# Optimization experiments

Measured on AMD Instinct MI355X. Metric: run time of the kernel, lower is better.

## Reference

```python
"""Hybrid bidirectional encoder trunk (DEPTH layers) applied to two request batches with shared weights.

Each layer: x += W_out[ concat( NA_heads(h), SWA_heads(h) ) ], h = RMSNorm(x), where one combined
input projection produces q/k/v for both head groups:
  * head group A: 2-D neighbourhood attention over the (ROWS x GRID_W) token grid, window
    min(8,ROWS) x 16 clamped at borders, learned per-head 2-D relative position bias;
  * head group B: bidirectional sliding-window grouped-query attention (|i-j| <= 128) with rotary
    positions and a learned per-head sink logit, computed in banded 128-token blocks;
then x += W_down[ relu(RMSNorm(x) W_up)^2 ]. A final RMSNorm is applied.

Inputs:  x_prompt (BATCH, SEQ, D_MODEL), x_sample (DEC_BATCH, DEC_SEQ, D_MODEL), stacked weights.
Outputs: (y_prompt (BATCH, SEQ, D_MODEL), y_sample (DEC_BATCH, DEC_SEQ, D_MODEL)).
"""
import jax, jax.numpy as jnp
from jax import lax
import numpy as np

D_MODEL = 1024
BATCH = 2
SEQ = 8192
DEPTH = 4
DEC_BATCH = 2
DEC_SEQ = 16384

HEAD_DIM = 64
NA_HEADS = 8
SWA_HEADS = 8
SWA_KV_HEADS = 2
NA_WIDTH = NA_HEADS * HEAD_DIM
SWA_WIDTH = SWA_HEADS * HEAD_DIM
SWA_KV_WIDTH = SWA_KV_HEADS * HEAD_DIM
MIX_WIDTH = NA_WIDTH + SWA_WIDTH
IN_WIDTH = 3 * NA_WIDTH + SWA_WIDTH + 2 * SWA_KV_WIDTH
D_FF = 4 * D_MODEL
GRID_W = 64
NA_ROWS_MAX = 8
NA_COLS = 16
WINDOW = 128
BLOCK = 128
ROPE_THETA = 10000.0
EPS = 1e-5
NEG = -1e30


def rms_norm(x, g):
    xf = x.astype(jnp.float32)
    y = xf * lax.rsqrt(jnp.mean(xf * xf, axis=-1, keepdims=True) + EPS)
    return (y * g.astype(jnp.float32)).astype(x.dtype)


def rope(x):
    s = x.shape[1]
    half = HEAD_DIM // 2
    inv = ROPE_THETA ** (-jnp.arange(half, dtype=jnp.float32) / half)
    ang = jnp.arange(s, dtype=jnp.float32)[:, None] * inv[None, :]
    cos = jnp.cos(ang)[None, :, None, :]
    sin = jnp.sin(ang)[None, :, None, :]
    xf = x.astype(jnp.float32)
    x1, x2 = xf[..., :half], xf[..., half:]
    return jnp.concatenate([x1 * cos - x2 * sin, x2 * cos + x1 * sin], axis=-1).astype(x.dtype)


def neighbourhood_attention(q, k, v, rpb):
    b, s, h, dh = q.shape
    rows = s // GRID_W
    wr = min(NA_ROWS_MAX, rows)
    wc = NA_COLS
    qg = q.reshape(b, rows, GRID_W, h, dh)
    kg = k.reshape(b, rows, GRID_W, h, dh)
    vg = v.reshape(b, rows, GRID_W, h, dh)
    cols = np.arange(GRID_W)
    col_start = np.clip(cols - wc // 2, 0, GRID_W - wc)
    col_idx = col_start[:, None] + np.arange(wc)[None, :]
    dc_idx = col_idx - cols[:, None] + (NA_COLS - 1)
    scale = dh ** -0.5
    rpb_f = rpb.astype(jnp.float32)

    def one_row(r):
        rs = jnp.clip(r - wr // 2, 0, rows - wr)
        q_r = lax.dynamic_index_in_dim(qg, r, axis=1, keepdims=False)
        k_rows = lax.dynamic_slice_in_dim(kg, rs, wr, axis=1)
        v_rows = lax.dynamic_slice_in_dim(vg, rs, wr, axis=1)
        k_win = k_rows[:, :, col_idx]
        v_win = v_rows[:, :, col_idx]
        dr_idx = rs + jnp.arange(wr) - r + (NA_ROWS_MAX - 1)
        bias = rpb_f[:, dr_idx][:, :, dc_idx]
        sc = jnp.einsum('bchd,brcjhd->bhcrj', q_r, k_win,
                        preferred_element_type=jnp.float32) * scale
        sc = sc + jnp.transpose(bias, (0, 2, 1, 3))[None]
        p = jax.nn.softmax(sc.reshape(b, h, GRID_W, wr * wc), axis=-1)
        p = p.reshape(b, h, GRID_W, wr, wc).astype(v.dtype)
        return jnp.einsum('bhcrj,brcjhd->bchd', p, v_win)

    out = lax.map(one_row, jnp.arange(rows))
    return jnp.transpose(out, (1, 0, 2, 3, 4)).reshape(b, s, h, dh)


def sliding_window_attention(q, k, v, sink):
    b, s, hq, dh = q.shape
    hkv = k.shape[2]
    g = hq // hkv
    nb = s // BLOCK
    scale = dh ** -0.5
    qb = q.reshape(b, nb, BLOCK, hkv, g, dh)

    def band(t):
        pad = jnp.zeros((b, BLOCK, hkv, dh), t.dtype)
        tp = jnp.concatenate([pad, t, pad], axis=1).reshape(b, nb + 2, BLOCK, hkv, dh)
        return jnp.concatenate([tp[:, :-2], tp[:, 1:-1], tp[:, 2:]], axis=2)

    kb, vb = band(k), band(v)
    sc = jnp.einsum('bnqkgd,bnjkd->bnkgqj', qb, kb,
                    preferred_element_type=jnp.float32) * scale
    blk = jnp.arange(nb)
    qpos = blk[:, None] * BLOCK + jnp.arange(BLOCK)[None, :]
    kpos = (blk[:, None] - 1) * BLOCK + jnp.arange(3 * BLOCK)[None, :]
    diff = qpos[:, :, None] - kpos[:, None, :]
    valid = (jnp.abs(diff) <= WINDOW) & (kpos[:, None, :] >= 0) & (kpos[:, None, :] < s)
    sc = jnp.where(valid[None, :, None, None], sc, NEG)
    sink_l = sink.astype(jnp.float32).reshape(hkv, g)[None, None, :, :, None, None]
    m = jnp.maximum(jnp.max(sc, axis=-1, keepdims=True), sink_l)
    p = jnp.exp(sc - m)
    denom = jnp.sum(p, axis=-1, keepdims=True) + jnp.exp(sink_l - m)
    out = jnp.einsum('bnkgqj,bnjkd->bnqkgd', (p / denom).astype(v.dtype), vb)
    return out.reshape(b, s, hq, dh)


def mixer(h, w_in, rpb, sink, w_out):
    b, s, _ = h.shape
    proj = h @ w_in
    o1 = NA_WIDTH
    o2 = 2 * NA_WIDTH
    o3 = 3 * NA_WIDTH
    o4 = o3 + SWA_WIDTH
    o5 = o4 + SWA_KV_WIDTH
    qa, ka, va, qs, ks, vs = jnp.split(proj, [o1, o2, o3, o4, o5], axis=-1)
    qa = qa.reshape(b, s, NA_HEADS, HEAD_DIM)
    ka = ka.reshape(b, s, NA_HEADS, HEAD_DIM)
    va = va.reshape(b, s, NA_HEADS, HEAD_DIM)
    qs = rope(qs.reshape(b, s, SWA_HEADS, HEAD_DIM))
    ks = rope(ks.reshape(b, s, SWA_KV_HEADS, HEAD_DIM))
    vs = vs.reshape(b, s, SWA_KV_HEADS, HEAD_DIM)
    oa = neighbourhood_attention(qa, ka, va, rpb).reshape(b, s, NA_WIDTH)
    ob = sliding_window_attention(qs, ks, vs, sink).reshape(b, s, SWA_WIDTH)
    return jnp.concatenate([oa, ob], axis=-1) @ w_out


def trunk(x, norm_mix, w_in, rpb, sink, w_out, norm_mlp, w_up, w_down, norm_final):
    for l in range(DEPTH):
        x = x + mixer(rms_norm(x, norm_mix[l]), w_in[l], rpb[l], sink[l], w_out[l])
        hdn = rms_norm(x, norm_mlp[l]) @ w_up[l]
        x = x + jnp.square(jax.nn.relu(hdn)) @ w_down[l]
    return rms_norm(x, norm_final)


def setup_inputs(seed: int = 0) -> dict:
    key = jax.random.key(seed)
    ks = jax.random.split(key, 12)
    f32 = jnp.float32
    x_prompt = jax.random.normal(ks[0], (BATCH, SEQ, D_MODEL), f32)
    x_sample = jax.random.normal(ks[1], (DEC_BATCH, DEC_SEQ, D_MODEL), f32)
    norm_mix = 1.0 + 0.05 * jax.random.normal(ks[2], (DEPTH, D_MODEL), f32)
    w_in = jax.random.normal(ks[3], (DEPTH, D_MODEL, IN_WIDTH), f32) * D_MODEL ** -0.5
    rpb = 0.1 * jax.random.normal(ks[4], (DEPTH, NA_HEADS, 2 * NA_ROWS_MAX - 1, 2 * NA_COLS - 1), f32)
    sink = 0.5 * jax.random.normal(ks[5], (DEPTH, SWA_HEADS), f32)
    w_out = jax.random.normal(ks[6], (DEPTH, MIX_WIDTH, D_MODEL), f32) * MIX_WIDTH ** -0.5
    norm_mlp = 1.0 + 0.05 * jax.random.normal(ks[7], (DEPTH, D_MODEL), f32)
    w_up = jax.random.normal(ks[8], (DEPTH, D_MODEL, D_FF), f32) * D_MODEL ** -0.5
    w_down = jax.random.normal(ks[9], (DEPTH, D_FF, D_MODEL), f32) * D_FF ** -0.5
    norm_final = 1.0 + 0.05 * jax.random.normal(ks[10], (D_MODEL,), f32)
    return {"x_prompt": x_prompt, "x_sample": x_sample, "norm_mix": norm_mix, "w_in": w_in,
            "rpb": rpb, "sink": sink, "w_out": w_out, "norm_mlp": norm_mlp, "w_up": w_up,
            "w_down": w_down, "norm_final": norm_final}


def reference(x_prompt, x_sample, norm_mix, w_in, rpb, sink, w_out, norm_mlp, w_up, w_down, norm_final):
    y_prompt = trunk(x_prompt, norm_mix, w_in, rpb, sink, w_out, norm_mlp, w_up, w_down, norm_final)
    y_sample = trunk(x_sample, norm_mix, w_in, rpb, sink, w_out, norm_mlp, w_up, w_down, norm_final)
    return (y_prompt, y_sample)
```

## Files before the change

kernel.hip:

```cpp
#include <hip/hip_runtime.h>
#include <hip/hip_cooperative_groups.h>
#include <cstdio>
#include <cstdint>
#include <cmath>
namespace cg = cooperative_groups;

#define LAS __attribute__((address_space(3)))
typedef unsigned short bf16_t;
typedef short bf16x8 __attribute__((ext_vector_type(8)));
typedef short s16x4 __attribute__((ext_vector_type(4)));
typedef float f32x4 __attribute__((ext_vector_type(4)));
typedef float f32x2 __attribute__((ext_vector_type(2)));
typedef unsigned u32x4 __attribute__((ext_vector_type(4)));
typedef unsigned u32x2 __attribute__((ext_vector_type(2)));
typedef __bf16 bf16x2_t __attribute__((ext_vector_type(2)));

constexpr int D = 1024, DEPTH = 4, NIN = 2304, FF = 4096;
constexpr int M_TOT = 49152, M_SPLIT = 16384;
constexpr int NCHUNK = 3, CHUNK_ROWS = M_TOT / NCHUNK;
constexpr float EPS = 1e-5f;
constexpr float LOG2E = 1.4426950408889634f;
constexpr float QSCALE = 0.125f * LOG2E;
constexpr int C_QA = 0, C_QS = 512, C_KA = 1024, C_VA = 1536, C_KS = 2048, C_VS = 2176;

constexpr size_t MiB = 1u << 20;
constexpr size_t WS_ROPE = 1 * MiB;
constexpr size_t WS_SSQ = 5 * MiB;
constexpr size_t WS_WIN = 8 * MiB;
constexpr size_t WS_WOUT = 26 * MiB;
constexpr size_t WS_WUP = 34 * MiB;
constexpr size_t WS_WDN = 66 * MiB;
constexpr size_t WS_XB = 98 * MiB;
constexpr size_t WS_QKV = 194 * MiB;
constexpr size_t WS_H = 194 * MiB;
constexpr size_t WS_END = 410 * MiB;

constexpr int KROW = 144;
constexpr int LDS_KS = 0, LDS_VS = 512 * KROW, LDS_BIAS = 2 * 512 * KROW, LDS_XM = LDS_BIAS + 2048, LDS_TOTAL = LDS_XM + 1024;
constexpr int LDS_BYTES = 151552;

__device__ __forceinline__ unsigned cvtpk(float lo, float hi) { f32x2 v = {lo, hi}; bf16x2_t b = __builtin_convertvector(v, bf16x2_t); return __builtin_bit_cast(unsigned, b); }
__device__ __forceinline__ float wave_sum(float v) {
#pragma unroll
    for (int o = 1; o < 64; o <<= 1) v += __shfl_xor(v, o);
    return v;
}

namespace pg8 {
constexpr int BM = 256, BK = 64, HALF = 128, HTB = HALF * BK * 2, STAGE_BYTES = 8 * HTB, NXCD = 8, WGM = 8;
__host__ __device__ __forceinline__ int lds_byte(int r, int c) { const int st = (r >> 4) * 2 + (c >> 5), rr = r & 15, cc = c & 31, ob = rr * 64 + cc * 2; return st * 1024 + (ob ^ (((ob >> 9) & 1) << 5)); }
__host__ __device__ __forceinline__ void stage_rc(int b, int& R, int& C) { const int st = b / 1024, sb = b % 1024, swz = sb ^ (((sb >> 9) & 1) << 5); R = (st >> 1) * 16 + swz / 64; C = (st & 1) * 32 + (swz % 64) / 2; }
__host__ __device__ __forceinline__ int perm32(int rho) { const int n = rho >> 4, i = rho & 15; return 8 * (i >> 2) + 4 * n + (i & 3); }

struct Unit { int pm, pn; };
struct Gemm { const bf16_t* A; const bf16_t* Bt; int M, N, K, lda, ldb; };

struct StaticOrder {
    int nM, nN, nwg, G, c;
    __device__ void init(int M, int N, int G_, int c_) { nM = M / BM; nN = N / BM; nwg = nM * nN; G = G_; c = c_; }
    __device__ bool next(int i, Unit& u) const {
        const long L = (long)i * G + c; if (L >= nwg) return false;
        int wgid = (int)L; { const int q = nwg / NXCD, r = nwg % NXCD, xcd = wgid % NXCD, off = wgid / NXCD; wgid = (xcd < r ? xcd * (q + 1) : r * (q + 1) + (xcd - r) * q) + off; }
        const int nig = WGM * nN, gid = wgid / nig, fm = gid * WGM, gsz = (nM - fm) < WGM ? (nM - fm) : WGM;
        u.pm = fm + ((wgid % nig) % gsz); u.pn = (wgid % nig) / gsz; return true;
    }
};

template <class Epi>
__device__ __forceinline__ void gemm_phase(LAS unsigned char* lds, const Gemm g, const StaticOrder& S, const Epi& E) {
    int tid = threadIdx.x; asm volatile("" : "+v"(tid));
    const int wid = __builtin_amdgcn_readfirstlane(tid >> 6), lane = tid & 63, wr = wid >> 2, wc = wid & 3, fr = lane & 15, fq = lane >> 4;
    const int K = g.K, nt = K / BK;
    unsigned voffA[2], voffB[2];
#pragma unroll
    for (int i = 0; i < 2; ++i) { int R, C; stage_rc(tid * 16 + i * 8192, R, C); const int Rb = Epi::PERM ? ((R & ~31) + perm32(R & 31)) : R;
        voffA[i] = (unsigned)(R * g.lda + C) * 2u; voffB[i] = (unsigned)(Rb * g.ldb + C) * 2u; }
    const size_t kstep = (size_t)(BK * 2);
    const size_t hstepA = (size_t)HALF * g.lda * 2, hstepB = (size_t)HALF * g.ldb * 2;
    const size_t tstepA = 2 * hstepA, tstepB = 2 * hstepB;
    const unsigned ldsw = (unsigned)wid * 1024u;
    const int aoff = lds_byte(wr * 64 + fr, fq * 8), boff = lds_byte(wc * 32 + fr, fq * 8);
#define PG8_SA(b, h) (((b) * 2 + (h)) * HTB)
#define PG8_SB(b, h) ((4 + (b) * 2 + (h)) * HTB)
#define PG8_STAGE(bufoff, gbase, voff) do { _Pragma("unroll") for (int _i = 0; _i < 2; ++_i) \
        __builtin_amdgcn_global_load_lds((const unsigned*)((const char*)(gbase) + (voff)[_i]), (LAS unsigned*)(lds + (bufoff) + ldsw + _i * 8192), 16, 0, 0); } while (0)
#define PG8_LDA(dst, b, h) do { _Pragma("unroll") for (int m = 0; m < 4; ++m) _Pragma("unroll") for (int k = 0; k < 2; ++k) dst[m][k] = *(const LAS bf16x8*)(lds + PG8_SA(b, h) + aoff + m * 2048 + k * 1024); } while (0)
#define PG8_LDB(dst, b, h) do { _Pragma("unroll") for (int n = 0; n < 2; ++n) _Pragma("unroll") for (int k = 0; k < 2; ++k) dst[n][k] = *(const LAS bf16x8*)(lds + PG8_SB(b, h) + boff + n * 2048 + k * 1024); } while (0)
#define PG8_MMA(ai, bj, At, Bt) do { __builtin_amdgcn_s_setprio(1); _Pragma("unroll") for (int m = 0; m < 4; ++m) _Pragma("unroll") for (int n = 0; n < 2; ++n) _Pragma("unroll") for (int k = 0; k < 2; ++k) \
        acc[ai][bj][m][n] = __builtin_amdgcn_mfma_f32_16x16x32_bf16(Bt[n][k], At[m][k], acc[ai][bj][m][n], 0, 0, 0); __builtin_amdgcn_s_setprio(0); } while (0)
#define PG8_WAIT_V(n) asm volatile("s_waitcnt vmcnt(" #n ")" ::: "memory")
#define PG8_WAIT_L(n) asm volatile("s_waitcnt lgkmcnt(" #n ")" ::: "memory")
#define PG8_BAR __builtin_amdgcn_s_barrier()
#define PG8_SCHED __builtin_amdgcn_sched_barrier(0)
    Unit cur, nxt; int ui = 0;
    if (!S.next(0, cur)) return;
    f32x4 acc[2][2][4][2];
#pragma unroll
    for (int a = 0; a < 2; ++a)
#pragma unroll
        for (int b = 0; b < 2; ++b)
#pragma unroll
            for (int m = 0; m < 4; ++m)
#pragma unroll
                for (int n = 0; n < 2; ++n) acc[a][b][m][n] = (f32x4){0.f, 0.f, 0.f, 0.f};
    bf16x8 At[4][2], B0[2][2], B1[2][2];
    const char* cA = (const char*)g.A + (size_t)cur.pm * tstepA; const char* cB = (const char*)g.Bt + (size_t)cur.pn * tstepB;
    PG8_STAGE(PG8_SB(0, 0), cB, voffB); PG8_STAGE(PG8_SB(0, 1), cB + hstepB, voffB); PG8_STAGE(PG8_SA(0, 0), cA, voffA); PG8_STAGE(PG8_SA(0, 1), cA + hstepA, voffA);
    if (wr == 1) PG8_BAR;
    PG8_WAIT_V(2); PG8_BAR;
    PG8_STAGE(PG8_SB(1, 0), cB + kstep, voffB); PG8_STAGE(PG8_SA(1, 0), cA + kstep, voffA); PG8_STAGE(PG8_SB(1, 1), cB + hstepB + kstep, voffB);
    PG8_WAIT_V(6); PG8_BAR;
    for (;;) {
        const bool has_next = S.next(ui + 1, nxt);
        const char* nA = has_next ? (const char*)g.A + (size_t)nxt.pm * tstepA : cA; const char* nB = has_next ? (const char*)g.Bt + (size_t)nxt.pn * tstepB : cB;
        for (int t = 0; t < nt; t += 2) {
            const bool last = (t == nt - 2);
            const char* a1 = cA + (size_t)(t + 1) * kstep;
            const char* a2 = last ? nA : cA + (size_t)(t + 2) * kstep; const char* b2 = last ? nB : cB + (size_t)(t + 2) * kstep;
            const char* a3 = a2 + kstep; const char* b3 = b2 + kstep;
            PG8_LDB(B0, 0, 0); PG8_LDB(B1, 0, 1); PG8_SCHED; PG8_LDA(At, 0, 0); PG8_STAGE(PG8_SA(1, 1), a1 + hstepA, voffA);
            PG8_WAIT_V(8); PG8_WAIT_L(0); PG8_BAR; PG8_MMA(0, 0, At, B0); PG8_MMA(0, 1, At, B1); PG8_BAR; PG8_SCHED;
            PG8_LDA(At, 0, 1); PG8_STAGE(PG8_SB(0, 0), b2, voffB); PG8_STAGE(PG8_SB(0, 1), b2 + hstepB, voffB); PG8_STAGE(PG8_SA(0, 0), a2, voffA);
            PG8_WAIT_V(8); PG8_WAIT_L(0); PG8_BAR; PG8_MMA(1, 0, At, B0); PG8_MMA(1, 1, At, B1); PG8_BAR; PG8_SCHED;
            PG8_LDB(B0, 1, 0); PG8_LDB(B1, 1, 1); PG8_SCHED; PG8_LDA(At, 1, 0); PG8_STAGE(PG8_SA(0, 1), a2 + hstepA, voffA);
            PG8_WAIT_V(8); PG8_WAIT_L(0); PG8_BAR; PG8_MMA(0, 0, At, B0); PG8_MMA(0, 1, At, B1); PG8_BAR; PG8_SCHED;
            PG8_LDA(At, 1, 1); PG8_STAGE(PG8_SB(1, 0), b3, voffB); PG8_STAGE(PG8_SB(1, 1), b3 + hstepB, voffB); PG8_STAGE(PG8_SA(1, 0), a3, voffA);
            PG8_WAIT_V(8); PG8_WAIT_L(0); PG8_BAR; PG8_MMA(1, 0, At, B0); PG8_MMA(1, 1, At, B1); PG8_BAR; PG8_SCHED;
        }
        if (wr == 0) PG8_BAR;
        E(acc, cur, wr, wc, fr, fq);
        if (!has_next) break;
#pragma unroll
        for (int a = 0; a < 2; ++a)
#pragma unroll
            for (int b = 0; b < 2; ++b)
#pragma unroll
                for (int m = 0; m < 4; ++m)
#pragma unroll
                    for (int n = 0; n < 2; ++n) acc[a][b][m][n] = (f32x4){0.f, 0.f, 0.f, 0.f};
        cur = nxt; cA = nA; cB = nB; ++ui;
        if (wr == 1) PG8_BAR;
    }
    PG8_WAIT_V(0);
    PG8_BAR;
#undef PG8_SA
#undef PG8_SB
#undef PG8_STAGE
#undef PG8_LDA
#undef PG8_LDB
#undef PG8_MMA
#undef PG8_WAIT_V
#undef PG8_WAIT_L
#undef PG8_BAR
#undef PG8_SCHED
}
}

__device__ __forceinline__ float row_rstd(const float* ssq, int row, int fq) {
    const f32x4 sp = *(const f32x4*)(ssq + (size_t)row * 16 + fq * 4);
    float s = (sp.x + sp.y) + (sp.z + sp.w);
    s += __shfl_xor(s, 16); s += __shfl_xor(s, 32);
    return rsqrtf(s * (1.0f / D) + EPS);
}
struct EpiQKV {
    static constexpr bool PERM = true;
    bf16_t* O; const float* ssq; const f32x4* rope;
    __device__ __forceinline__ void operator()(const f32x4 (&acc)[2][2][4][2], const pg8::Unit& u, int wr, int wc, int fr, int fq) const {
        const int pn = u.pn;
        const float qs = (pn < 4) ? QSCALE : 1.f;
        const int col0 = pn * 256 + wc * 32 + 8 * fq;
        const int i0h = 8 * (wc & 1) + 2 * fq;
#pragma unroll
        for (int ai = 0; ai < 2; ++ai)
#pragma unroll
            for (int m = 0; m < 4; ++m) {
                const int row = u.pm * 256 + ai * 128 + wr * 64 + m * 16 + fr;
                const float rs = row_rstd(ssq, row, fq) * qs;
                const int pos = row < M_SPLIT ? (row & 8191) : (row & 16383);
                bf16_t* rowp = O + (size_t)row * NIN + col0;
#pragma unroll
                for (int bj = 0; bj < 2; ++bj) {
                    f32x4 v0 = acc[ai][bj][m][0] * rs, v1 = acc[ai][bj][m][1] * rs;
                    const bool do_rope = (pn == 2) || (pn == 3) || (pn == 8 && bj == 0);
                    if (do_rope) {
                        const f32x4* rp = rope + (size_t)pos * 16 + i0h;
                        const f32x4 r0 = rp[0], r1 = rp[1];
                        v0 = (f32x4){v0.x * r0.x - v0.y * r0.y, v0.y * r0.x + v0.x * r0.y, v0.z * r0.z - v0.w * r0.w, v0.w * r0.z + v0.z * r0.w};
                        v1 = (f32x4){v1.x * r1.x - v1.y * r1.y, v1.y * r1.x + v1.x * r1.y, v1.z * r1.z - v1.w * r1.w, v1.w * r1.z + v1.z * r1.w};
                    }
                    u32x4 w; w.x = cvtpk(v0.x, v0.y); w.y = cvtpk(v0.z, v0.w); w.z = cvtpk(v1.x, v1.y); w.w = cvtpk(v1.z, v1.w);
                    *(u32x4*)(rowp + bj * 128) = w;
                }
            }
    }
};
struct EpiUp {
    static constexpr bool PERM = true;
    bf16_t* O; const float* ssq; int row0;
    __device__ __forceinline__ void operator()(const f32x4 (&acc)[2][2][4][2], const pg8::Unit& u, int wr, int wc, int fr, int fq) const {
        const int col0 = u.pn * 256 + wc * 32 + 8 * fq;
#pragma unroll
        for (int ai = 0; ai < 2; ++ai)
#pragma unroll
            for (int m = 0; m < 4; ++m) {
                const int rl = u.pm * 256 + ai * 128 + wr * 64 + m * 16 + fr;
                const float rs = row_rstd(ssq, row0 + rl, fq);
                bf16_t* rowp = O + (size_t)rl * FF + col0;
#pragma unroll
                for (int bj = 0; bj < 2; ++bj) {
                    f32x4 v0 = acc[ai][bj][m][0] * rs, v1 = acc[ai][bj][m][1] * rs;
                    v0 = __builtin_elementwise_max(v0, (f32x4){0.f, 0.f, 0.f, 0.f}); v1 = __builtin_elementwise_max(v1, (f32x4){0.f, 0.f, 0.f, 0.f});
                    v0 = v0 * v0; v1 = v1 * v1;
                    u32x4 w; w.x = cvtpk(v0.x, v0.y); w.y = cvtpk(v0.z, v0.w); w.z = cvtpk(v1.x, v1.y); w.w = cvtpk(v1.z, v1.w);
                    *(u32x4*)(rowp + bj * 128) = w;
                }
            }
    }
};
struct EpiRes {
    static constexpr bool PERM = false;
    const float* base0; const float* base1; float* out; bf16_t* xb; float* ssq; int row0;
    __device__ __forceinline__ void operator()(const f32x4 (&acc)[2][2][4][2], const pg8::Unit& u, int wr, int wc, int fr, int fq) const {
        const int col0 = u.pn * 256 + wc * 32 + 4 * fq;
#pragma unroll
        for (int ai = 0; ai < 2; ++ai)
#pragma unroll
            for (int m = 0; m < 4; ++m) {
                const int row = row0 + u.pm * 256 + ai * 128 + wr * 64 + m * 16 + fr;
                const float* bp = (row < M_SPLIT ? base0 + (size_t)row * D : base1 + (size_t)(row - M_SPLIT) * D) + col0;
                float* op = out + (size_t)row * D + col0; bf16_t* xp = xb + (size_t)row * D + col0;
                float s = 0.f;
#pragma unroll
                for (int bj = 0; bj < 2; ++bj)
#pragma unroll
                    for (int n = 0; n < 2; ++n) {
                        const f32x4 b = *(const f32x4*)(bp + bj * 128 + n * 16);
                        const f32x4 v = b + acc[ai][bj][m][n];
                        *(f32x4*)(op + bj * 128 + n * 16) = v;
                        s += (v.x * v.x + v.y * v.y) + (v.z * v.z + v.w * v.w);
                        u32x2 w; w.x = cvtpk(v.x, v.y); w.y = cvtpk(v.z, v.w);
                        *(u32x2*)(xp + bj * 128 + n * 16) = w;
                    }
                s += __shfl_xor(s, 16); s += __shfl_xor(s, 32);
                if (fq == 0) ssq[(size_t)row * 16 + u.pn * 4 + wc] = s;
            }
    }
};

__device__ __forceinline__ f32x4 mfma16(bf16x8 a, bf16x8 b, f32x4 c) { return __builtin_amdgcn_mfma_f32_16x16x32_bf16(a, b, c, 0, 0, 0); }
typedef short v4i16_t __attribute__((ext_vector_type(4)));
__device__ __forceinline__ s16x4 tr_read(LAS unsigned char* p) { return __builtin_bit_cast(s16x4, __builtin_amdgcn_ds_read_tr16_b64_v4i16((LAS v4i16_t*)p)); }
__device__ __forceinline__ bf16x8 pack_p(const f32x4& a, const f32x4& b) {
    u32x4 w; w.x = cvtpk(a.x, a.y); w.y = cvtpk(a.z, a.w); w.z = cvtpk(b.x, b.y); w.w = cvtpk(b.z, b.w); return __builtin_bit_cast(bf16x8, w);
}
__device__ __forceinline__ void pv_pair(f32x4 (&o)[4], LAS unsigned char* vaddr, bf16x8 pf) {
#pragma unroll
    for (int db = 0; db < 4; ++db) {
        const s16x4 a = tr_read(vaddr + db * 32), b = tr_read(vaddr + 16 * KROW + db * 32);
        const bf16x8 vf = (bf16x8){a[0], a[1], a[2], a[3], b[0], b[1], b[2], b[3]};
        o[db] = mfma16(vf, pf, o[db]);
    }
}

__device__ __forceinline__ void na_unit(LAS unsigned char* lds, bf16_t* QKV, const float* rpb_l, int h, int g) {
    int tid = threadIdx.x; asm volatile("" : "+v"(tid));
    const int lane = tid & 63, w = __builtin_amdgcn_readfirstlane(tid >> 6);
    const int glo = g < 128 ? 0 : (g < 256 ? 128 : (g < 512 ? 256 : 512));
    const int rows = g < 256 ? 128 : 256;
    int rs = g - 4; rs = rs < glo ? glo : rs; rs = rs > glo + rows - 8 ? glo + rows - 8 : rs;
    {
        const bf16_t* kb = QKV + (size_t)rs * 64 * NIN + C_KA + 64 * h;
        u32x4 kr[8], vr[8];
#pragma unroll
        for (int i = 0; i < 8; ++i) { const int idx = tid + 512 * i, kidx = idx >> 3, ch = idx & 7; const bf16_t* p = kb + (size_t)kidx * NIN + ch * 8;
            kr[i] = *(const u32x4*)p; vr[i] = *(const u32x4*)(p + (C_VA - C_KA)); }
#pragma unroll
        for (int i = 0; i < 8; ++i) { const int idx = tid + 512 * i, kidx = idx >> 3, ch = idx & 7;
            *(LAS u32x4*)(lds + LDS_KS + kidx * KROW + ch * 16) = kr[i]; *(LAS u32x4*)(lds + LDS_VS + kidx * KROW + ch * 16) = vr[i]; }
    }
    LAS float* bias = (LAS float*)(lds + LDS_BIAS);
    if (tid < 465) bias[tid] = rpb_l[h * 465 + tid] * LOG2E;
    const int jc = w & 3, half = w >> 2, n = lane & 15, q4 = lane >> 4;
    bf16_t* qp = QKV + ((size_t)g * 64 + 16 * jc + n) * NIN + C_QA + 64 * h;
    const bf16x8 qf0 = *(const bf16x8*)(qp + 8 * q4), qf1 = *(const bf16x8*)(qp + 32 + 8 * q4);
    __syncthreads();
    const int cb = jc == 0 ? 0 : (jc == 1 ? 8 : (jc == 2 ? 24 : 32));
    f32x4 s[4][2];
#pragma unroll
    for (int jr = 0; jr < 4; ++jr)
#pragma unroll
        for (int t = 0; t < 2; ++t) {
            const LAS unsigned char* kp = lds + LDS_KS + (64 * (4 * half + jr) + cb + 16 * t + n) * KROW + q4 * 16;
            const bf16x8 k0 = *(const LAS bf16x8*)kp, k1 = *(const LAS bf16x8*)(kp + 64);
            f32x4 z = (f32x4){0.f, 0.f, 0.f, 0.f};
            z = mfma16(k0, qf0, z); z = mfma16(k1, qf1, z);
            s[jr][t] = z;
        }
    const int c = 16 * jc + n; int cs = c - 8; cs = cs < 0 ? 0 : cs; cs = cs > 48 ? 48 : cs;
    float mx = -1e30f;
#pragma unroll
    for (int jr = 0; jr < 4; ++jr) {
        const int brow = (rs + 4 * half + jr - g + 7) * 31;
#pragma unroll
        for (int t = 0; t < 2; ++t)
#pragma unroll
            for (int i = 0; i < 4; ++i) {
                const int kc = cb + 16 * t + 4 * q4 + i;
                const bool valid = (kc >= cs) && (kc < cs + 16);
                const float bv = bias[valid ? brow + (kc - c + 15) : 0];
                const float v = valid ? s[jr][t][i] + bv : -1e30f;
                s[jr][t][i] = v; mx = fmaxf(mx, v);
            }
    }
    mx = fmaxf(mx, __shfl_xor(mx, 16)); mx = fmaxf(mx, __shfl_xor(mx, 32));
    LAS float* xm = (LAS float*)(lds + LDS_XM);
    if (q4 == 0) xm[w * 16 + n] = mx;
    __syncthreads();
    mx = fmaxf(mx, xm[(w ^ 4) * 16 + n]);
    float l = 0.f;
#pragma unroll
    for (int jr = 0; jr < 4; ++jr)
#pragma unroll
        for (int t = 0; t < 2; ++t)
#pragma unroll
            for (int i = 0; i < 4; ++i) { const float p = __builtin_amdgcn_exp2f(s[jr][t][i] - mx); s[jr][t][i] = p; l += p; }
    l += __shfl_xor(l, 16); l += __shfl_xor(l, 32);
    f32x4 o[4];
#pragma unroll
    for (int db = 0; db < 4; ++db) o[db] = (f32x4){0.f, 0.f, 0.f, 0.f};
#pragma unroll
    for (int jr = 0; jr < 4; ++jr) {
        LAS unsigned char* va = lds + LDS_VS + (64 * (4 * half + jr) + cb + 4 * q4 + (n >> 2)) * KROW + (n & 3) * 8;
        pv_pair(o, va, pack_p(s[jr][0], s[jr][1]));
    }
    LAS float* scr = (LAS float*)(lds + LDS_KS) + (w & 3) * (17 * 64);
    if (half == 1) {
#pragma unroll
        for (int db = 0; db < 4; ++db)
#pragma unroll
            for (int i = 0; i < 4; ++i) scr[(db * 4 + i) * 64 + lane] = o[db][i];
        scr[16 * 64 + lane] = l;
    }
    __syncthreads();
    if (half == 0) {
        l += scr[16 * 64 + lane];
        const float inv = 1.0f / l;
#pragma unroll
        for (int db = 0; db < 4; ++db) {
            f32x4 v = o[db];
#pragma unroll
            for (int i = 0; i < 4; ++i) v[i] = (v[i] + scr[(db * 4 + i) * 64 + lane]) * inv;
            u32x2 wv; wv.x = cvtpk(v.x, v.y); wv.y = cvtpk(v.z, v.w);
            *(u32x2*)(qp + 16 * db + 4 * q4) = wv;
        }
    }
    __syncthreads();
}

__device__ __forceinline__ void swa_unit(LAS unsigned char* lds, bf16_t* QKV, const float* sink_l, int kvh, int pb) {
    int tid = threadIdx.x; asm volatile("" : "+v"(tid));
    const int lane = tid & 63, w = __builtin_amdgcn_readfirstlane(tid >> 6);
    const int P0 = 32 * pb;
    const int slo = P0 < 8192 ? 0 : (P0 < 16384 ? 8192 : (P0 < 32768 ? 16384 : 32768));
    const int shi = P0 < 8192 ? 8192 : (P0 < 16384 ? 16384 : (P0 < 32768 ? 32768 : 49152));
    {
        u32x4 kr[5], vr[5];
#pragma unroll
        for (int i = 0; i < 5; ++i) { const int idx = tid + 512 * i, kidx = idx >> 3, ch = idx & 7; const int tok = P0 - 128 + kidx;
            const bool ok = (idx < 304 * 8) && tok >= slo && tok < shi;
            const bf16_t* p = QKV + (size_t)(ok ? tok : P0) * NIN + C_KS + 64 * kvh + ch * 8;
            const u32x4 z = (u32x4){0u, 0u, 0u, 0u};
            const u32x4 a = *(const u32x4*)p, b = *(const u32x4*)(p + (C_VS - C_KS));
            kr[i] = ok ? a : z; vr[i] = ok ? b : z; }
#pragma unroll
        for (int i = 0; i < 5; ++i) { const int idx = tid + 512 * i, kidx = idx >> 3, ch = idx & 7;
            if (idx < 304 * 8) { *(LAS u32x4*)(lds + LDS_KS + kidx * KROW + ch * 16) = kr[i]; *(LAS u32x4*)(lds + LDS_VS + kidx * KROW + ch * 16) = vr[i]; } }
    }
    const int hq = 4 * kvh + (w & 3), pg = w >> 2, n = lane & 15, q4 = lane >> 4;
    const int p0 = P0 + 16 * pg;
    bf16_t* qp = QKV + (size_t)(p0 + n) * NIN + C_QS + 64 * hq;
    const bf16x8 qf0 = *(const bf16x8*)(qp + 8 * q4), qf1 = *(const bf16x8*)(qp + 32 + 8 * q4);
    const float sinkv = sink_l[hq] * LOG2E;
    __syncthreads();
    f32x4 s[9][2];
#pragma unroll
    for (int j = 0; j < 9; ++j)
#pragma unroll
        for (int t = 0; t < 2; ++t) {
            const LAS unsigned char* kp = lds + LDS_KS + (16 * pg + 32 * j + 16 * t + n) * KROW + q4 * 16;
            const bf16x8 k0 = *(const LAS bf16x8*)kp, k1 = *(const LAS bf16x8*)(kp + 64);
            f32x4 z = (f32x4){0.f, 0.f, 0.f, 0.f};
            z = mfma16(k0, qf0, z); z = mfma16(k1, qf1, z);
            s[j][t] = z;
        }
    float mx = -1e30f;
#pragma unroll
    for (int j = 0; j < 9; ++j)
#pragma unroll
        for (int t = 0; t < 2; ++t)
#pragma unroll
            for (int i = 0; i < 4; ++i) {
                const int dl = 32 * j + 16 * t + 4 * q4 + i - 128 - n;
                const int key = p0 + n + dl;
                const bool valid = (dl >= -128) && (dl <= 128) && (key >= slo) && (key < shi);
                const float v = valid ? s[j][t][i] : -1e30f;
                s[j][t][i] = v; mx = fmaxf(mx, v);
            }
    mx = fmaxf(mx, __shfl_xor(mx, 16)); mx = fmaxf(mx, __shfl_xor(mx, 32));
    mx = fmaxf(mx, sinkv);
    float l = 0.f;
#pragma unroll
    for (int j = 0; j < 9; ++j)
#pragma unroll
        for (int t = 0; t < 2; ++t)
#pragma unroll
            for (int i = 0; i < 4; ++i) { const float p = __builtin_amdgcn_exp2f(s[j][t][i] - mx); s[j][t][i] = p; l += p; }
    l += __shfl_xor(l, 16); l += __shfl_xor(l, 32);
    l += __builtin_amdgcn_exp2f(sinkv - mx);
    f32x4 o[4];
#pragma unroll
    for (int db = 0; db < 4; ++db) o[db] = (f32x4){0.f, 0.f, 0.f, 0.f};
#pragma unroll
    for (int j = 0; j < 9; ++j) {
        LAS unsigned char* va = lds + LDS_VS + (16 * pg + 32 * j + 4 * q4 + (n >> 2)) * KROW + (n & 3) * 8;
        pv_pair(o, va, pack_p(s[j][0], s[j][1]));
    }
    const float inv = 1.0f / l;
#pragma unroll
    for (int db = 0; db < 4; ++db) {
        const f32x4 v = o[db] * inv;
        u32x2 wv; wv.x = cvtpk(v.x, v.y); wv.y = cvtpk(v.z, v.w);
        *(u32x2*)(qp + 16 * db + 4 * q4) = wv;
    }
    __syncthreads();
}

__device__ __forceinline__ int win_src(int n) {
    if (n < 512) return n;
    if (n < 1024) { const int p = n - 512, pp = p & 63; return 1536 + (p & ~63) + (pp >> 1) + ((pp & 1) << 5); }
    if (n < 1536) return 512 + (n - 1024);
    if (n < 2048) return 1024 + (n - 1536);
    if (n < 2176) { const int p = n - 2048, pp = p & 63; return 2048 + (p & ~63) + (pp >> 1) + ((pp & 1) << 5); }
    return n;
}
__device__ __forceinline__ void transpose_item(const float* W, int K, int N, bf16_t* WT, const float* gain, bool inmap, LAS float* scr, int item, int lane) {
    const int nblk = N / 32, kb = item / nblk, nb = item % nblk, k0 = 64 * kb, n0 = 32 * nb;
    const int nphys = n0 + (lane & 31), src = inmap ? win_src(nphys) : nphys;
#pragma unroll 8
    for (int i = 0; i < 32; ++i) { const int kk = 2 * i + (lane >> 5); const float gv = gain ? gain[k0 + kk] : 1.f; scr[kk * 33 + (lane & 31)] = W[(size_t)(k0 + kk) * N + src] * gv; }
    asm volatile("s_waitcnt lgkmcnt(0)" ::: "memory");
    const int c = lane & 7;
#pragma unroll
    for (int j = 0; j < 4; ++j) { const int n = (lane >> 3) + 8 * j; const LAS float* s = scr + (8 * c) * 33 + n;
        u32x4 o; o.x = cvtpk(s[0 * 33], s[1 * 33]); o.y = cvtpk(s[2 * 33], s[3 * 33]); o.z = cvtpk(s[4 * 33], s[5 * 33]); o.w = cvtpk(s[6 * 33], s[7 * 33]);
        *(u32x4*)(WT + (size_t)(n0 + n) * K + k0 + 8 * c) = o; }
    asm volatile("s_waitcnt lgkmcnt(0)" ::: "memory");
}
__device__ __forceinline__ void sincos_acc(float ang, float& co, float& si) {
    const double a = (double)ang;
    const double q = __builtin_rint(a * 0.63661977236758134308);
    double r = __builtin_fma(-q, 1.57079632679489655800e+00, a); r = __builtin_fma(-q, 6.12323399573676603587e-17, r);
    const double r2 = r * r;
    double sp = -2.50521083854417187751e-08; sp = sp * r2 + 2.75573192239858906526e-06; sp = sp * r2 - 1.98412698412698412698e-04; sp = sp * r2 + 8.33333333333333333333e-03; sp = sp * r2 - 1.66666666666666666667e-01;
    const double sn = r + r * r2 * sp;
    double cp = 2.08767569878680989792e-09; cp = cp * r2 - 2.75573192239858906526e-07; cp = cp * r2 + 2.48015873015873015873e-05; cp = cp * r2 - 1.38888888888888888889e-03; cp = cp * r2 + 4.16666666666666666667e-02; cp = cp * r2 - 0.5;
    const double cn = 1.0 + r2 * cp;
    const int qi = ((int)q) & 3;
    const double c2 = (qi == 0) ? cn : (qi == 1) ? -sn : (qi == 2) ? -cn : sn;
    const double s2 = (qi == 0) ? sn : (qi == 1) ? cn : (qi == 2) ? -sn : -cn;
    co = (float)c2; si = (float)s2;
}

struct Args {
    const float* xp; const float* xs; const float* norm_mix; const float* w_in; const float* rpb; const float* sink; const float* w_out;
    const float* norm_mlp; const float* w_up; const float* w_down; const float* norm_final;
    float* out; unsigned char* ws;
    float inv_freq[32];
};

__global__ void __launch_bounds__(512, 2) mega_fwd(Args a) {
    extern __shared__ __attribute__((aligned(16))) unsigned char lds_raw[];
    LAS unsigned char* lds = (LAS unsigned char*)lds_raw;
    cg::grid_group grid = cg::this_grid();
    const int tid = threadIdx.x, lane = tid & 63, wave = __builtin_amdgcn_readfirstlane(tid >> 6);
    const int G = gridDim.x, bx = blockIdx.x;
    const int gw = bx * 8 + wave, NGW = G * 8;
    unsigned char* ws = a.ws;
    float* rope = (float*)(ws + WS_ROPE); float* ssq = (float*)(ws + WS_SSQ);
    bf16_t* Win = (bf16_t*)(ws + WS_WIN); bf16_t* Wout = (bf16_t*)(ws + WS_WOUT); bf16_t* Wup = (bf16_t*)(ws + WS_WUP); bf16_t* Wdn = (bf16_t*)(ws + WS_WDN);
    bf16_t* XB = (bf16_t*)(ws + WS_XB); bf16_t* QKV = (bf16_t*)(ws + WS_QKV); bf16_t* HB = (bf16_t*)(ws + WS_H);
    float* out = a.out;

    {
        LAS float* scr = (LAS float*)(lds + wave * 16384);
        constexpr int I_IN = (D / 64) * (NIN / 32), I_OUT = (D / 64) * (D / 32), I_UP = (D / 64) * (FF / 32), I_DN = (FF / 64) * (D / 32);
        constexpr int I_LAYER = I_IN + I_OUT + I_UP + I_DN;
        for (int it = gw; it < DEPTH * I_LAYER; it += NGW) {
            const int l = it / I_LAYER; int r = it % I_LAYER;
            if (r < I_IN) { transpose_item(a.w_in + (size_t)l * D * NIN, D, NIN, Win + (size_t)l * NIN * D, a.norm_mix + l * D, true, scr, r, lane); continue; } r -= I_IN;
            if (r < I_OUT) { transpose_item(a.w_out + (size_t)l * D * D, D, D, Wout + (size_t)l * D * D, nullptr, false, scr, r, lane); continue; } r -= I_OUT;
            if (r < I_UP) { transpose_item(a.w_up + (size_t)l * D * FF, D, FF, Wup + (size_t)l * FF * D, a.norm_mlp + l * D, false, scr, r, lane); continue; } r -= I_UP;
            transpose_item(a.w_down + (size_t)l * FF * D, FF, D, Wdn + (size_t)l * D * FF, nullptr, false, scr, r, lane);
        }
        for (int row = gw; row < M_TOT; row += NGW) {
            const float* xr = (row < M_SPLIT ? a.xp + (size_t)row * D : a.xs + (size_t)(row - M_SPLIT) * D);
            float s = 0.f;
#pragma unroll
            for (int j = 0; j < 4; ++j) { const f32x4 v = *(const f32x4*)(xr + 4 * lane + 256 * j); s += (v.x * v.x + v.y * v.y) + (v.z * v.z + v.w * v.w);
                u32x2 wv; wv.x = cvtpk(v.x, v.y); wv.y = cvtpk(v.z, v.w); *(u32x2*)(XB + (size_t)row * D + 4 * lane + 256 * j) = wv; }
            s = wave_sum(s);
            if (lane < 16) ssq[(size_t)row * 16 + lane] = (lane == 0) ? s : 0.f;
        }
        for (int e = bx * 512 + tid; e < 16384 * 32; e += G * 512) {
            const int pos = e >> 5, i = e & 31; float co, si; sincos_acc((float)pos * a.inv_freq[i], co, si);
            rope[2 * e] = co; rope[2 * e + 1] = si;
        }
    }
    grid.sync();

    for (int l = 0; l < DEPTH; ++l) {
        {
            pg8::Gemm g{XB, Win + (size_t)l * NIN * D, M_TOT, NIN, D, D, D}; pg8::StaticOrder S; S.init(M_TOT, NIN, G, bx);
            EpiQKV E{QKV, ssq, (const f32x4*)rope};
#ifndef NO_G1
            pg8::gemm_phase<EpiQKV>(lds, g, S, E);
#endif
        }
        grid.sync();
        {
            const float* rpb_l = a.rpb + (size_t)l * 8 * 465; const float* sink_l = a.sink + l * 8;
            for (int i = bx; i < 9216; i += G) {
                const int k3 = i / 3, r3 = i % 3;
#ifndef NO_NA
                if (r3 < 2) { const int u = 2 * k3 + r3; na_unit(lds, QKV, rpb_l, u / 768, u % 768); }
#endif
#ifndef NO_SWA
                if (r3 == 2) { swa_unit(lds, QKV, sink_l, k3 / 1536, k3 % 1536); }
#endif
            }
        }
        grid.sync();
        {
            pg8::Gemm g{QKV, Wout + (size_t)l * D * D, M_TOT, D, D, NIN, D}; pg8::StaticOrder S; S.init(M_TOT, D, G, bx);
            EpiRes E{l == 0 ? a.xp : out, l == 0 ? a.xs : out + (size_t)M_SPLIT * D, out, XB, ssq, 0};
#ifndef NO_G2
            pg8::gemm_phase<EpiRes>(lds, g, S, E);
#endif
        }
        grid.sync();
        for (int c = 0; c < NCHUNK; ++c) {
            const int row0 = c * CHUNK_ROWS;
            {
                pg8::Gemm g{XB + (size_t)row0 * D, Wup + (size_t)l * FF * D, CHUNK_ROWS, FF, D, D, D}; pg8::StaticOrder S; S.init(CHUNK_ROWS, FF, G, bx);
                EpiUp E{HB, ssq, row0};
#ifndef NO_G3
                pg8::gemm_phase<EpiUp>(lds, g, S, E);
#endif
            }
            grid.sync();
            {
                pg8::Gemm g{HB, Wdn + (size_t)l * D * FF, CHUNK_ROWS, D, FF, FF, FF}; pg8::StaticOrder S; S.init(CHUNK_ROWS, D, G, bx);
                EpiRes E{out, out + (size_t)M_SPLIT * D, out, XB, ssq, row0};
#ifndef NO_G4
                pg8::gemm_phase<EpiRes>(lds, g, S, E);
#endif
            }
            grid.sync();
        }
    }
    for (int row = gw; row < M_TOT; row += NGW) {
        float s = (lane < 16) ? ssq[(size_t)row * 16 + lane] : 0.f;
        s = wave_sum(s);
        const float rs = rsqrtf(s * (1.0f / D) + EPS);
        float* xr = out + (size_t)row * D;
#pragma unroll
        for (int j = 0; j < 4; ++j) { const f32x4 v = *(const f32x4*)(xr + 4 * lane + 256 * j); const f32x4 gv = *(const f32x4*)(a.norm_final + 4 * lane + 256 * j);
            *(f32x4*)(xr + 4 * lane + 256 * j) = v * rs * gv; }
    }
}

extern "C" void kernel_launch(void* const* d_in, const int* in_sizes, int n_in, void* d_out, int out_size, void* d_ws, size_t ws_size, hipStream_t stream) {
    static int grid = 0;
    if (grid == 0) {
        if (n_in != 11 || out_size != M_TOT * D || ws_size < WS_END) { fprintf(stderr, "kernel_launch: unexpected shapes (n_in %d out %d ws %zu)\n", n_in, out_size, ws_size); grid = -1; return; }
        int dev = 0, cus = 0, per_cu = 0;
        hipGetDevice(&dev);
        hipDeviceGetAttribute(&cus, hipDeviceAttributeMultiprocessorCount, dev);
        hipFuncSetAttribute((const void*)mega_fwd, hipFuncAttributeMaxDynamicSharedMemorySize, LDS_BYTES);
        hipOccupancyMaxActiveBlocksPerMultiprocessor(&per_cu, (const void*)mega_fwd, 512, LDS_BYTES);
        if (per_cu < 1) { fprintf(stderr, "kernel_launch: occupancy query says %d blocks per CU\n", per_cu); per_cu = 1; }
        (void)hipGetLastError();
        grid = cus * 1;
    }
    if (grid < 0) return;
    Args a{};
    a.xp = (const float*)d_in[0]; a.xs = (const float*)d_in[1]; a.norm_mix = (const float*)d_in[2]; a.w_in = (const float*)d_in[3]; a.rpb = (const float*)d_in[4];
    a.sink = (const float*)d_in[5]; a.w_out = (const float*)d_in[6]; a.norm_mlp = (const float*)d_in[7]; a.w_up = (const float*)d_in[8]; a.w_down = (const float*)d_in[9];
    a.norm_final = (const float*)d_in[10]; a.out = (float*)d_out; a.ws = (unsigned char*)d_ws;
    for (int i = 0; i < 32; ++i) a.inv_freq[i] = (float)pow(10000.0, -(double)i / 32.0);
    void* args[] = {&a};
    hipError_t e = hipLaunchCooperativeKernel((const void*)mega_fwd, dim3(grid), dim3(512), args, LDS_BYTES, stream);
    if (e != hipSuccess) fprintf(stderr, "kernel_launch: cooperative launch failed: %s (grid %d)\n", hipGetErrorString(e), grid);
}
```

Measured before the change: 7.100 ms.

## Replace cooperative grid syncs with hierarchical per-XCD atomic barrier

Swaps the cooperative-groups grid.sync between layer phases for a custom two-level barrier. Blocks first count arrivals per XCD (read from the XCC_ID hardware register), then one representative per XCD meets at a top-level counter, with generation counters for reuse. The aim is to cut cross-die atomic traffic and barrier latency, paid roughly twenty times per run. In exchange it adds spin loops with a timeout escape hatch and relies on correct release/acquire fencing and hardware-register behaviour.

```diff
diff --git a/kernel.hip b/kernel.hip
--- a/kernel.hip
+++ b/kernel.hip
@@ -37,6 +37,7 @@
 
 constexpr int KROW = 144;
 constexpr int LDS_KS = 0, LDS_VS = 512 * KROW, LDS_BIAS = 2 * 512 * KROW, LDS_XM = LDS_BIAS + 2048, LDS_TOTAL = LDS_XM + 1024;
+constexpr int LDS_BST = LDS_TOTAL;
 constexpr int LDS_BYTES = 151552;
 
 __device__ __forceinline__ unsigned cvtpk(float lo, float hi) { f32x2 v = {lo, hi}; bf16x2_t b = __builtin_convertvector(v, bf16x2_t); return __builtin_bit_cast(unsigned, b); }
@@ -471,6 +472,67 @@
     co = (float)c2; si = (float)s2;
 }
 
+#define XB_TMO      128
+#define XB_XCNT(j)  (256  + 64 * (j))
+#define XB_XSUB(j)  (1280 + 64 * (j))
+#define XB_XGEN(j)  (2304 + 64 * (j))
+#define XB_TOP      3328
+#define XB_TOPGEN   3392
+#define XCD_BAR_WORDS 3456
+#define XB_SPIN_CAP (1u << 18)
+__device__ __forceinline__ unsigned xb_ld(unsigned* p)              { return __hip_atomic_load(p, __ATOMIC_RELAXED, __HIP_MEMORY_SCOPE_AGENT); }
+__device__ __forceinline__ unsigned xb_add(unsigned* p, unsigned v) { return __hip_atomic_fetch_add(p, v, __ATOMIC_RELAXED, __HIP_MEMORY_SCOPE_AGENT); }
+__device__ __forceinline__ unsigned xb_xcc_id() { return (unsigned)__builtin_amdgcn_s_getreg((3 << 11) | 20) & 0xFu; }
+#define XB_SPIN(cond, bar) do { unsigned _sp = 0; while (cond) { __builtin_amdgcn_s_sleep(1); \
+    if ((++_sp & 255u) == 0u) { if (xb_ld(&(bar)[XB_TMO])) break; if (_sp > XB_SPIN_CAP) { atomicAdd(&(bar)[XB_TMO], 1u); break; } } } } while (0)
+struct XcdBarrier { unsigned* bar; unsigned x; volatile LAS unsigned* st; };
+__device__ __forceinline__ XcdBarrier xcd_barrier_post(unsigned* bar, volatile LAS unsigned* st) {
+    XcdBarrier b; b.bar = bar; b.x = xb_xcc_id(); b.st = st;
+    if (threadIdx.x == 0) (void)xb_add(&bar[XB_XCNT(b.x)], 1u);
+    return b;
+}
+__device__ __forceinline__ void xcd_barrier_complete(unsigned* bar, unsigned x, unsigned& nloc, unsigned& nx) {
+    const unsigned G = gridDim.x * gridDim.y * gridDim.z;
+    unsigned sum, cnt, mine, sp = 0u;
+    for (;;) {
+        sum = 0u; cnt = 0u; mine = 0u;
+#pragma unroll
+        for (unsigned j = 0; j < 16; ++j) { const unsigned c = xb_ld(&bar[XB_XCNT(j)]); sum += c; cnt += (c > 0u) ? 1u : 0u; mine = (j == x) ? c : mine; }
+        if (sum == G) break;
+        __builtin_amdgcn_s_sleep(1);
+        if ((++sp & 255u) == 0u) { if (xb_ld(&bar[XB_TMO])) break; if (sp > XB_SPIN_CAP) { atomicAdd(&bar[XB_TMO], 1u); break; } }
+    }
+    nloc = mine > 0u ? mine : 1u; nx = cnt > 0u ? cnt : 1u;
+}
+__device__ __forceinline__ void xcd_barrier(const XcdBarrier& b) {
+    asm volatile("s_waitcnt vmcnt(0)" ::: "memory");
+    __syncthreads();
+    if (threadIdx.x == 0) {
+        unsigned* bar = b.bar;
+        __builtin_amdgcn_s_waitcnt(0);
+        unsigned nloc = b.st[0], nx = b.st[1];
+        if (nloc == 0u) { xcd_barrier_complete(bar, b.x, nloc, nx); b.st[0] = nloc; b.st[1] = nx; }
+        const unsigned old = xb_add(&bar[XB_XSUB(b.x)], 1u);
+        const unsigned gen = old / nloc;
+        if (old + 1u == (gen + 1u) * nloc) {
+            __builtin_amdgcn_fence(__ATOMIC_RELEASE, "agent");
+            asm volatile("s_waitcnt vmcnt(0)" ::: "memory");
+            const unsigned og = xb_add(&bar[XB_TOP], 1u);
+            const unsigned tg = og / nx;
+            if (og + 1u == (tg + 1u) * nx) xb_add(&bar[XB_TOPGEN], 1u);
+            else XB_SPIN(xb_ld(&bar[XB_TOPGEN]) == tg, bar);
+            __builtin_amdgcn_fence(__ATOMIC_ACQUIRE, "agent");
+            xb_add(&bar[XB_XGEN(b.x)], 1u);
+            asm volatile("s_waitcnt vmcnt(0)" ::: "memory");
+        } else {
+            XB_SPIN(xb_ld(&bar[XB_XGEN(b.x)]) == gen, bar);
+            __builtin_amdgcn_fence(__ATOMIC_ACQUIRE, "agent");
+            asm volatile("s_waitcnt vmcnt(0)" ::: "memory");
+        }
+    }
+    __syncthreads();
+}
+
 struct Args {
     const float* xp; const float* xs; const float* norm_mix; const float* w_in; const float* rpb; const float* sink; const float* w_out;
     const float* norm_mlp; const float* w_up; const float* w_down; const float* norm_final;
@@ -490,6 +552,10 @@
     bf16_t* Win = (bf16_t*)(ws + WS_WIN); bf16_t* Wout = (bf16_t*)(ws + WS_WOUT); bf16_t* Wup = (bf16_t*)(ws + WS_WUP); bf16_t* Wdn = (bf16_t*)(ws + WS_WDN);
     bf16_t* XB = (bf16_t*)(ws + WS_XB); bf16_t* QKV = (bf16_t*)(ws + WS_QKV); bf16_t* HB = (bf16_t*)(ws + WS_H);
     float* out = a.out;
+    unsigned* barw = (unsigned*)ws;
+    if (bx == 0) for (int i = tid; i < XCD_BAR_WORDS; i += 512) barw[i] = 0u;
+    volatile LAS unsigned* bst = (volatile LAS unsigned*)(lds + LDS_BST);
+    if (tid < 4) bst[tid] = 0u;
 
     {
         LAS float* scr = (LAS float*)(lds + wave * 16384);
@@ -517,6 +583,7 @@
         }
     }
     grid.sync();
+    const XcdBarrier xbar = xcd_barrier_post(barw, bst);
 
     for (int l = 0; l < DEPTH; ++l) {
         {
@@ -526,7 +593,7 @@
             pg8::gemm_phase<EpiQKV>(lds, g, S, E);
 #endif
         }
-        grid.sync();
+        xcd_barrier(xbar);
         {
             const float* rpb_l = a.rpb + (size_t)l * 8 * 465; const float* sink_l = a.sink + l * 8;
             for (int i = bx; i < 9216; i += G) {
@@ -539,7 +606,7 @@
 #endif
             }
         }
-        grid.sync();
+        xcd_barrier(xbar);
         {
             pg8::Gemm g{QKV, Wout + (size_t)l * D * D, M_TOT, D, D, NIN, D}; pg8::StaticOrder S; S.init(M_TOT, D, G, bx);
             EpiRes E{l == 0 ? a.xp : out, l == 0 ? a.xs : out + (size_t)M_SPLIT * D, out, XB, ssq, 0};
@@ -547,7 +614,7 @@
             pg8::gemm_phase<EpiRes>(lds, g, S, E);
 #endif
         }
-        grid.sync();
+        xcd_barrier(xbar);
         for (int c = 0; c < NCHUNK; ++c) {
             const int row0 = c * CHUNK_ROWS;
             {
@@ -557,7 +624,7 @@
                 pg8::gemm_phase<EpiUp>(lds, g, S, E);
 #endif
             }
-            grid.sync();
+            xcd_barrier(xbar);
             {
                 pg8::Gemm g{HB, Wdn + (size_t)l * D * FF, CHUNK_ROWS, D, FF, FF, FF}; pg8::StaticOrder S; S.init(CHUNK_ROWS, D, G, bx);
                 EpiRes E{out, out + (size_t)M_SPLIT * D, out, XB, ssq, row0};
@@ -565,7 +632,7 @@
                 pg8::gemm_phase<EpiRes>(lds, g, S, E);
 #endif
             }
-            grid.sync();
+            xcd_barrier(xbar);
         }
     }
     for (int row = gw; row < M_TOT; row += NGW) {
```

Measured after the change: 6.402 ms. -9.8%, faster.
